# Optimization experiments

Measured on AMD Instinct MI355X. Metric: run time of the kernel, lower is better.

## Reference

```python
"""Hybrid bidirectional encoder trunk: DEPTH layers of a parallel-branch (Griffin-style gated merge) mixer followed by a dense SwiGLU FFN, with Gemma-2 sandwich RMSNorm around both sub-layers.

Mixer per layer (all branches read the same pre-normed input h):
  one combined input projection h @ w_in -> [q | k | v | convB | convC | convX | gate_attn | gate_conv]
  branch A: windowed GQA (|i-j| <= 128, bidirectional) with learned per-head sink logit, partial rotary
            (theta 500000, first quarter of each head dim), computed over banded 128-query blocks
  branch B: short gated conv  B * dwconv3_centred(C * X)
  each branch projected to D_MODEL, merged by per-channel sigmoid gates, then one output projection.
Inputs: x (BATCH, SEQ, D_MODEL) float32 plus stacked per-layer weights. Output: (BATCH, SEQ, D_MODEL).
"""
import jax, jax.numpy as jnp
from jax import lax
import numpy as np

D_MODEL = 1024
BATCH = 8
SEQ = 4096
DEPTH = 4

N_HEADS = 16
HEAD_DIM = D_MODEL // N_HEADS
N_KV_HEADS = 4
GROUP = N_HEADS // N_KV_HEADS
ROT_DIM = HEAD_DIM // 4
ROPE_THETA = 500000.0
WINDOW = 128
BLOCK = 128
CONV_WIDTH = D_MODEL
CONV_K = 3
D_FF = -(-8 * D_MODEL // (3 * 256)) * 256
Q_W = N_HEADS * HEAD_DIM
KV_W = N_KV_HEADS * HEAD_DIM
IN_COLS = Q_W + 2 * KV_W + 3 * CONV_WIDTH + 2 * D_MODEL
RMS_EPS = 1e-6
NEG_INF = -1e30


def rms_norm(x, g):
    xf = x.astype(jnp.float32)
    y = xf * lax.rsqrt(jnp.mean(xf * xf, axis=-1, keepdims=True) + RMS_EPS)
    return (y * g.astype(jnp.float32)).astype(x.dtype)


def rope_tables(seq):
    pos = jnp.arange(seq, dtype=jnp.float32)
    inv = jnp.power(ROPE_THETA, -jnp.arange(0, ROT_DIM, 2, dtype=jnp.float32) / ROT_DIM)
    ang = pos[:, None] * inv[None, :]
    return jnp.cos(ang), jnp.sin(ang)


def partial_rope(t, cos, sin):
    tf = t.astype(jnp.float32)
    half = ROT_DIM // 2
    x1, x2, rest = tf[..., :half], tf[..., half:ROT_DIM], tf[..., ROT_DIM:]
    c, s = cos[None, :, None, :], sin[None, :, None, :]
    out = jnp.concatenate([x1 * c - x2 * s, x2 * c + x1 * s, rest], axis=-1)
    return out.astype(t.dtype)


def band_attention(q, k, v, sink):
    b, s = q.shape[0], q.shape[1]
    nb = s // BLOCK
    qb = q.reshape(b, nb, BLOCK, N_KV_HEADS, GROUP, HEAD_DIM).transpose(1, 0, 2, 3, 4, 5)

    def windows(t):
        tp = jnp.pad(t, ((0, 0), (BLOCK, BLOCK), (0, 0), (0, 0)))
        tb = tp.reshape(b, nb + 2, BLOCK, N_KV_HEADS, HEAD_DIM)
        w = jnp.concatenate([tb[:, :-2], tb[:, 1:-1], tb[:, 2:]], axis=2)
        return w.transpose(1, 0, 2, 3, 4)

    kw, vw = windows(k), windows(v)
    blk = jnp.arange(nb)
    q_idx = blk[:, None] * BLOCK + jnp.arange(BLOCK)[None, :]
    k_idx = (blk[:, None] - 1) * BLOCK + jnp.arange(3 * BLOCK)[None, :]
    mask = ((jnp.abs(q_idx[:, :, None] - k_idx[:, None, :]) <= WINDOW)
            & (k_idx[:, None, :] >= 0) & (k_idx[:, None, :] < s))
    sink_f = sink.astype(jnp.float32).reshape(N_KV_HEADS, GROUP)[None, :, :, None, None]
    scale = HEAD_DIM ** -0.5

    def one_block(args):
        qi, ki, vi, mi = args
        sc = jnp.einsum('bqkgd,bskd->bkgqs', qi.astype(jnp.float32), ki.astype(jnp.float32)) * scale
        sc = jnp.where(mi[None, None, None], sc, NEG_INF)
        m = jnp.maximum(jnp.max(sc, axis=-1, keepdims=True), sink_f)
        p = jnp.exp(sc - m)
        denom = jnp.sum(p, axis=-1, keepdims=True) + jnp.exp(sink_f - m)
        o = jnp.einsum('bkgqs,bskd->bqkgd', p / denom, vi.astype(jnp.float32))
        return o.astype(qi.dtype)

    o = lax.map(one_block, (qb, kw, vw, mask))
    return o.transpose(1, 0, 2, 3, 4, 5).reshape(b, s, Q_W)


def short_conv(u, w):
    up = jnp.pad(u, ((0, 0), (1, 1), (0, 0)))
    return up[:, :-2] * w[0] + up[:, 1:-1] * w[1] + up[:, 2:] * w[2]


def setup_inputs(seed: int = 0) -> dict:
    key = jax.random.key(seed)
    ks = jax.random.split(key, 16)
    f32 = jnp.float32

    def nrm(k, shape, fan_in):
        return jax.random.normal(k, shape, f32) * (fan_in ** -0.5)

    def gain(k):
        return 1.0 + 0.05 * jax.random.normal(k, (DEPTH, D_MODEL), f32)

    return {
        "x": jax.random.normal(ks[0], (BATCH, SEQ, D_MODEL), f32),
        "g_pre_mix": gain(ks[1]),
        "w_in": nrm(ks[2], (DEPTH, D_MODEL, IN_COLS), D_MODEL),
        "attn_sink": 0.5 * jax.random.normal(ks[3], (DEPTH, N_HEADS), f32),
        "conv_w": nrm(ks[4], (DEPTH, CONV_K, CONV_WIDTH), CONV_K),
        "w_attn_proj": nrm(ks[5], (DEPTH, Q_W, D_MODEL), Q_W),
        "w_conv_proj": nrm(ks[6], (DEPTH, CONV_WIDTH, D_MODEL), CONV_WIDTH),
        "w_out": nrm(ks[7], (DEPTH, D_MODEL, D_MODEL), D_MODEL),
        "g_post_mix": gain(ks[8]),
        "g_pre_ffn": gain(ks[9]),
        "w_gate": nrm(ks[10], (DEPTH, D_MODEL, D_FF), D_MODEL),
        "w_up": nrm(ks[11], (DEPTH, D_MODEL, D_FF), D_MODEL),
        "w_down": nrm(ks[12], (DEPTH, D_FF, D_MODEL), D_FF),
        "g_post_ffn": gain(ks[13]),
    }


def reference(x, g_pre_mix, w_in, attn_sink, conv_w, w_attn_proj, w_conv_proj, w_out,
              g_post_mix, g_pre_ffn, w_gate, w_up, w_down, g_post_ffn):
    b, s, _ = x.shape
    cos, sin = rope_tables(s)
    splits = np.cumsum([Q_W, KV_W, KV_W, CONV_WIDTH, CONV_WIDTH, CONV_WIDTH, D_MODEL]).tolist()
    for l in range(DEPTH):
        h = rms_norm(x, g_pre_mix[l])
        z = h @ w_in[l]
        q, k, v, cb, cc, cx, ga, gb = jnp.split(z, splits, axis=-1)
        q = partial_rope(q.reshape(b, s, N_HEADS, HEAD_DIM), cos, sin)
        k = partial_rope(k.reshape(b, s, N_KV_HEADS, HEAD_DIM), cos, sin)
        v = v.reshape(b, s, N_KV_HEADS, HEAD_DIM)
        y_attn = band_attention(q, k, v, attn_sink[l]) @ w_attn_proj[l]
        y_conv = (cb * short_conv(cc * cx, conv_w[l])) @ w_conv_proj[l]
        mix = (jax.nn.sigmoid(ga) * y_attn + jax.nn.sigmoid(gb) * y_conv) @ w_out[l]
        x = x + rms_norm(mix, g_post_mix[l])
        h = rms_norm(x, g_pre_ffn[l])
        f = (jax.nn.silu(h @ w_gate[l]) * (h @ w_up[l])) @ w_down[l]
        x = x + rms_norm(f, g_post_ffn[l])
    return x
```

## Files before the change

### kernel.hip

```cpp
#include <hip/hip_runtime.h>
#include <hip/hip_cooperative_groups.h>
#include <cstdio>
#include <cstdint>
namespace cg = cooperative_groups;

#ifndef MK_MULTI
#define MK_MULTI 0
#endif

#define LAS __attribute__((address_space(3)))
typedef unsigned short bf16_t;
typedef short bf16x8 __attribute__((ext_vector_type(8)));
typedef float f32x4 __attribute__((ext_vector_type(4)));
typedef float f32x16 __attribute__((ext_vector_type(16)));
typedef unsigned u32x4 __attribute__((ext_vector_type(4)));
typedef unsigned u32x2 __attribute__((ext_vector_type(2)));

constexpr int BATCH = 8, SEQ = 4096, DM = 1024, DEPTH = 4, NH = 16, HD = 64, NKV = 4, DFF = 2816;
constexpr int T = BATCH * SEQ;
constexpr int INC = 6656;
constexpr int NGU = 2 * DFF;
constexpr float RMS_EPS = 1e-6f;
constexpr float LOG2E = 1.4426950408889634f;
constexpr float QSCALE = 0.125f * LOG2E;
constexpr int NWAVES = 8, NTHREADS = 512;
constexpr int LDS_BYTES = 131072;
constexpr int NPHASES = 1 + 8 * DEPTH;

constexpr size_t MiB = 1u << 20;
constexpr size_t WS_ROPE = 0;
constexpr size_t WS_W0 = 1 * MiB, WS_WSTRIDE = 36 * MiB;
constexpr size_t WS_H = 73 * MiB;
constexpr size_t WS_Z = 137 * MiB;
constexpr size_t ZQ = 0, ZK = 64 * MiB, ZV = 80 * MiB, ZCB = 96 * MiB, ZU = 160 * MiB, ZSGA = 224 * MiB, ZSGB = 288 * MiB;
constexpr size_t ZY = 0, ZACT = 128 * MiB;
constexpr size_t WS_END = WS_Z + 352 * MiB;
constexpr size_t WO_IN = 0, WO_A = (size_t)INC * DM, WO_C = WO_A + (size_t)DM * DM, WO_O = WO_C + (size_t)DM * DM,
                 WO_GU = WO_O + (size_t)DM * DM, WO_D = WO_GU + (size_t)NGU * DM, WO_END = WO_D + (size_t)DM * DFF;
static_assert(WO_END * 2 <= WS_WSTRIDE, "weight buffer");
static_assert(ZACT + (size_t)T * DFF * 2 <= 352 * MiB, "act overlay");

typedef float f32x2_t __attribute__((ext_vector_type(2))); typedef __bf16 bf16x2_t __attribute__((ext_vector_type(2)));
__device__ __forceinline__ unsigned cvt_pk_bf16(float lo, float hi) { const f32x2_t v = {lo, hi}; const bf16x2_t b = __builtin_convertvector(v, bf16x2_t); return __builtin_bit_cast(unsigned, b); }
__device__ __forceinline__ float bf_lo(unsigned u) { return __uint_as_float(u << 16); }
__device__ __forceinline__ float bf_hi(unsigned u) { return __uint_as_float(u & 0xffff0000u); }
__device__ __forceinline__ float fast_sigmoid(float g) { return __builtin_amdgcn_rcpf(1.0f + __builtin_amdgcn_exp2f(-g * LOG2E)); }
__device__ __forceinline__ float wave_sum(float v) {
#pragma unroll
    for (int o = 1; o < 64; o <<= 1) v += __shfl_xor(v, o);
    return v;
}

namespace pg8 {
constexpr int BM = 256, BK = 64, HALF = 128, HTB = HALF * BK * 2, STAGE_BYTES = 8 * HTB, NXCD = 8, WGM = 8;
__host__ __device__ __forceinline__ int lds_byte(int r, int c) { const int st = (r >> 4) * 2 + (c >> 5), rr = r & 15, cc = c & 31, ob = rr * 64 + cc * 2; return st * 1024 + (ob ^ (((ob >> 9) & 1) << 5)); }
__host__ __device__ __forceinline__ void stage_rc(int b, int& R, int& C) { const int st = b / 1024, sb = b % 1024, swz = sb ^ (((sb >> 9) & 1) << 5); R = (st >> 1) * 16 + swz / 64; C = (st & 1) * 32 + (swz % 64) / 2; }
__host__ __device__ __forceinline__ int perm32(int rho) { const int n = rho >> 4, i = rho & 15; return 8 * (i >> 2) + 4 * n + (i & 3); }

struct Unit { int pm, pn, kind; };
struct Order {
    int nM, nN, nwg, G, c;
    __device__ void init(int M, int N, int G_, int c_) { nM = M / BM; nN = N / BM; nwg = nM * nN; G = G_; c = c_; }
    __device__ bool tile(long L, int& pm, int& pn) const {
        if (L >= nwg) return false;
        int wgid = (int)L; { const int q = nwg / NXCD, r = nwg % NXCD, xcd = wgid % NXCD, off = wgid / NXCD; wgid = (xcd < r ? xcd * (q + 1) : r * (q + 1) + (xcd - r) * q) + off; }
        const int nig = WGM * nN, gid = wgid / nig, fm = gid * WGM, gsz = (nM - fm) < WGM ? (nM - fm) : WGM;
        pm = fm + ((wgid % nig) % gsz); pn = (wgid % nig) / gsz; return true;
    }
};
struct SchedG {
    Order o; const char* A; const char* Bt; size_t ta, tb;
    __device__ __forceinline__ bool next(int i, Unit& u) const { u.kind = 0; return o.tile((long)i * o.G + o.c, u.pm, u.pn); }
    __device__ __forceinline__ const char* aptr(const Unit& u) const { return A + (size_t)u.pm * ta; }
    __device__ __forceinline__ const char* bptr(const Unit& u) const { return Bt + (size_t)u.pn * tb; }
    __device__ __forceinline__ bool keep(const Unit&) const { return false; }
};
struct SchedPair {
    Order o; const char* A0; const char* A1; const char* B0; const char* B1; size_t ta, tb;
    __device__ __forceinline__ bool next(int i, Unit& u) const { u.kind = i & 1; return o.tile((long)(i >> 1) * o.G + o.c, u.pm, u.pn); }
    __device__ __forceinline__ const char* aptr(const Unit& u) const { return (u.kind ? A1 : A0) + (size_t)u.pm * ta; }
    __device__ __forceinline__ const char* bptr(const Unit& u) const { return (u.kind ? B1 : B0) + (size_t)u.pn * tb; }
    __device__ __forceinline__ bool keep(const Unit& u) const { return u.kind == 0; }
};

template <class Epi, class Sched, bool ALIGN_EPI, bool SP2>
__device__ __forceinline__ void gemm_phase(LAS unsigned char* lds, const int tid, const int K, const Sched& S, const Epi& E) {
    const int wid = __builtin_amdgcn_readfirstlane(tid >> 6), lane = tid & 63, wr = wid >> 2, wc = wid & 3, fr = lane & 15, fq = lane >> 4;
    const int nt = K / BK;
    unsigned voffA[2], voffB[2];
#pragma unroll
    for (int i = 0; i < 2; ++i) { int R, C; stage_rc(tid * 16 + i * 8192, R, C); const int Rb = Epi::PERM ? ((R & ~31) + perm32(R & 31)) : R;
        voffA[i] = (unsigned)(R * K + C) * 2u; voffB[i] = (unsigned)(Rb * K + C) * 2u; }
    const size_t kstep = (size_t)(BK * 2);
    const size_t hstep = (size_t)HALF * K * 2;
    const unsigned ldsw = (unsigned)wid * 1024u;
    const int aoff = lds_byte(wr * 64 + fr, fq * 8), boff = lds_byte(wc * 32 + fr, fq * 8);
#define PG8_SA(b, h) (((b) * 2 + (h)) * HTB)
#define PG8_SB(b, h) ((4 + (b) * 2 + (h)) * HTB)
#define PG8_STAGE(bufoff, gbase, voff) do { _Pragma("unroll") for (int _i = 0; _i < 2; ++_i) \
        __builtin_amdgcn_global_load_lds((const unsigned*)((const char*)(gbase) + (voff)[_i]), (LAS unsigned*)(lds + (bufoff) + ldsw + _i * 8192), 16, 0, 0); } while (0)
#define PG8_LDA(dst, b, h) do { _Pragma("unroll") for (int m = 0; m < 4; ++m) _Pragma("unroll") for (int k = 0; k < 2; ++k) dst[m][k] = *(const LAS bf16x8*)(lds + PG8_SA(b, h) + aoff + m * 2048 + k * 1024); } while (0)
#define PG8_LDB(dst, b, h) do { _Pragma("unroll") for (int n = 0; n < 2; ++n) _Pragma("unroll") for (int k = 0; k < 2; ++k) dst[n][k] = *(const LAS bf16x8*)(lds + PG8_SB(b, h) + boff + n * 2048 + k * 1024); } while (0)
#define PG8_MMA(ai, bj, At, Bt) do { __builtin_amdgcn_s_setprio(1); _Pragma("unroll") for (int m = 0; m < 4; ++m) _Pragma("unroll") for (int n = 0; n < 2; ++n) _Pragma("unroll") for (int k = 0; k < 2; ++k) \
        acc[ai][bj][m][n] = __builtin_amdgcn_mfma_f32_16x16x32_bf16(Bt[n][k], At[m][k], acc[ai][bj][m][n], 0, 0, 0); __builtin_amdgcn_s_setprio(0); } while (0)
#define PG8_WAIT_V(n) asm volatile("s_waitcnt vmcnt(" #n ")" ::: "memory")
#define PG8_WAIT_L(n) asm volatile("s_waitcnt lgkmcnt(" #n ")" ::: "memory")
#define PG8_BAR __builtin_amdgcn_s_barrier()
#define PG8_SCHED __builtin_amdgcn_sched_barrier(0)
    Unit cur, nxt; int ui = 0;
    if (!S.next(0, cur)) return;
    f32x4 acc[2][2][4][2];
#pragma unroll
// ... 190 lines not shown
struct EpiF32 {
    static constexpr bool PERM = false;
    float* Y;
    __device__ __forceinline__ void operator()(Acc& acc, const pg8::Unit& u, int wr, int wc, int fr, int fq) const {
        const int row0 = u.pm * 256 + wr * 64 + fr, col0 = u.pn * 256 + wc * 32 + 4 * fq;
#pragma unroll
        for (int ai = 0; ai < 2; ++ai)
#pragma unroll
            for (int m = 0; m < 4; ++m) { float* rowp = Y + (size_t)(row0 + ai * 128 + m * 16) * 1024 + col0;
#pragma unroll
                for (int bj = 0; bj < 2; ++bj)
#pragma unroll
                    for (int n = 0; n < 2; ++n) *(f32x4*)(rowp + bj * 128 + n * 16) = acc[ai][bj][m][n]; }
    }
};
struct EpiAct {
    static constexpr bool PERM = true;
    bf16_t* ACT;
    __device__ __forceinline__ void operator()(Acc& acc, const pg8::Unit& u, int wr, int wc, int fr, int fq) const {
        const int row0 = u.pm * 256 + wr * 64 + fr, col0 = u.pn * 128 + wc * 32 + 8 * fq;
#pragma unroll
        for (int ai = 0; ai < 2; ++ai)
#pragma unroll
            for (int m = 0; m < 4; ++m) {
                f32x4 v0, v1;
#pragma unroll
                for (int j = 0; j < 4; ++j) { const float g0 = acc[ai][0][m][0][j], g1 = acc[ai][0][m][1][j];
                    v0[j] = g0 * fast_sigmoid(g0) * acc[ai][1][m][0][j]; v1[j] = g1 * fast_sigmoid(g1) * acc[ai][1][m][1][j]; }
                store8(ACT + (size_t)(row0 + ai * 128 + m * 16) * DFF + col0, v0, v1);
            }
    }
};

__device__ __forceinline__ int qperm(int p) { return (p & 3) | ((p & 4) << 1) | ((p & 8) >> 1); }
__device__ __forceinline__ int win_src_col(int n) {
    if (n < 1280) { const int p = n & 63; return (n & ~63) + (p < 16 ? qperm(p) : p); }
    if (n < 2560) return n;
    if (n < 4608) { const int t = n - 2560, j = t >> 8, c = t & 255; return (c < 128) ? 2560 + 128 * j + c : 3584 + 128 * j + (c - 128); }
    return n;
}
__device__ __forceinline__ void transpose_item(const float* W, int K, int N, int srcc, bf16_t* WT, int n0, int k0, LAS float* scr, int lane) {
#pragma unroll 8
    for (int i = 0; i < 32; ++i) { const int kk = 2 * i + (lane >> 5); scr[kk * 33 + (lane & 31)] = W[(size_t)(k0 + kk) * N + srcc]; }
    asm volatile("s_waitcnt lgkmcnt(0)" ::: "memory");
    const int c = lane & 7;
#pragma unroll
    for (int j = 0; j < 4; ++j) { const int n = (lane >> 3) + 8 * j; const LAS float* s = scr + (8 * c) * 33 + n;
        u32x4 o; o.x = cvt_pk_bf16(s[0 * 33], s[1 * 33]); o.y = cvt_pk_bf16(s[2 * 33], s[3 * 33]); o.z = cvt_pk_bf16(s[4 * 33], s[5 * 33]); o.w = cvt_pk_bf16(s[6 * 33], s[7 * 33]);
        *(u32x4*)(WT + (size_t)(n0 + n) * K + k0 + 8 * c) = o; }
    asm volatile("s_waitcnt lgkmcnt(0)" ::: "memory");
}
__device__ __forceinline__ void convert_layer(const float* w_in, const float* w_attn, const float* w_conv, const float* w_out, const float* w_gate, const float* w_up, const float* w_down, bf16_t* wb, LAS unsigned char* lds, int gw, int ngw, int wave, int lane) {
    LAS float* scr = (LAS float*)(lds + wave * 8448);
    constexpr int I_IN = (DM / 64) * (INC / 32), I_SQ = (DM / 64) * (DM / 32), I_GU = (DM / 64) * (NGU / 32), I_D = (DFF / 64) * (DM / 32);
    constexpr int NITEMS = I_IN + 3 * I_SQ + I_GU + I_D;
    for (int it = gw; it < NITEMS; it += ngw) {
        int r = it;
        if (r < I_IN) { const int nb = r % (INC / 32), kb = r / (INC / 32); transpose_item(w_in, DM, INC, win_src_col(nb * 32 + (lane & 31)), wb + WO_IN, nb * 32, kb * 64, scr, lane); continue; } r -= I_IN;
        if (r < 3 * I_SQ) { const int which = r / I_SQ; r -= which * I_SQ; const int nb = r % (DM / 32), kb = r / (DM / 32);
            const float* src = which == 0 ? w_attn : (which == 1 ? w_conv : w_out);
            transpose_item(src, DM, DM, nb * 32 + (lane & 31), wb + WO_A + (size_t)which * DM * DM, nb * 32, kb * 64, scr, lane); continue; } r -= 3 * I_SQ;
        if (r < I_GU) { const int nb = r % (NGU / 32), kb = r / (NGU / 32); const int n0 = nb * 32, j = n0 >> 8, c = n0 & 255;
            const float* src = (c < 128) ? w_gate : w_up;
            transpose_item(src, DM, DFF, 128 * j + (c & 127) + (lane & 31), wb + WO_GU, n0, kb * 64, scr, lane); continue; } r -= I_GU;
        { const int nb = r % (DM / 32), kb = r / (DM / 32); transpose_item(w_down, DFF, DM, nb * 32 + (lane & 31), wb + WO_D, nb * 32, kb * 64, scr, lane); }
    }
}

__device__ __forceinline__ void rownorm_phase(const float* X, const float* g, bf16_t* Hout, int gw, int ngw, int lane) {
    f32x4 gv[4];
#pragma unroll
    for (int j = 0; j < 4; ++j) gv[j] = *(const f32x4*)(g + 4 * lane + 256 * j);
    for (int row = gw; row < T; row += ngw) {
        const float* xr = X + (size_t)row * DM + 4 * lane; f32x4 v[4]; float s = 0.f;
#pragma unroll
        for (int j = 0; j < 4; ++j) { v[j] = *(const f32x4*)(xr + 256 * j); s += (v[j][0] * v[j][0] + v[j][1] * v[j][1]) + (v[j][2] * v[j][2] + v[j][3] * v[j][3]); }
        const float rs = 1.0f / sqrtf(wave_sum(s) * (1.0f / DM) + RMS_EPS);
        bf16_t* hr = Hout + (size_t)row * DM + 4 * lane;
#pragma unroll
        for (int j = 0; j < 4; ++j) { const f32x4 o = v[j] * rs * gv[j]; u32x2 w; w.x = cvt_pk_bf16(o[0], o[1]); w.y = cvt_pk_bf16(o[2], o[3]); *(u32x2*)(hr + 256 * j) = w; }
    }
}
template <bool HASH>
__device__ __forceinline__ void rowpass_phase(const float* Y, const float* xbase, float* xout, bf16_t* Hout, const float* gpost, const float* gpre, int gw, int ngw, int lane) {
    f32x4 gp[4], gq[4];
#pragma unroll
    for (int j = 0; j < 4; ++j) { gp[j] = *(const f32x4*)(gpost + 4 * lane + 256 * j); gq[j] = HASH ? *(const f32x4*)(gpre + 4 * lane + 256 * j) : (f32x4){0.f, 0.f, 0.f, 0.f}; }
    for (int row = gw; row < T; row += ngw) {
        const size_t ro = (size_t)row * DM + 4 * lane;
        f32x4 y[4], x[4]; float s = 0.f;
#pragma unroll
        for (int j = 0; j < 4; ++j) { y[j] = *(const f32x4*)(Y + ro + 256 * j); x[j] = *(const f32x4*)(xbase + ro + 256 * j); s += (y[j][0] * y[j][0] + y[j][1] * y[j][1]) + (y[j][2] * y[j][2] + y[j][3] * y[j][3]); }
        const float rs = 1.0f / sqrtf(wave_sum(s) * (1.0f / DM) + RMS_EPS);
        float s2 = 0.f;
#pragma unroll
        for (int j = 0; j < 4; ++j) { x[j] = x[j] + y[j] * rs * gp[j]; *(f32x4*)(xout + ro + 256 * j) = x[j]; s2 += (x[j][0] * x[j][0] + x[j][1] * x[j][1]) + (x[j][2] * x[j][2] + x[j][3] * x[j][3]); }
        if (HASH) {
            const float rs2 = 1.0f / sqrtf(wave_sum(s2) * (1.0f / DM) + RMS_EPS);
#pragma unroll
            for (int j = 0; j < 4; ++j) { const f32x4 o = x[j] * rs2 * gq[j]; u32x2 w; w.x = cvt_pk_bf16(o[0], o[1]); w.y = cvt_pk_bf16(o[2], o[3]); *(u32x2*)(Hout + ro + 256 * j) = w; }
        }
    }
}

__device__ __forceinline__ void sincos_d(double x, double& s, double& c) {
    const double TWO_PI = 6.283185307179586476925286766559, INV_TWO_PI = 0.15915494309189533576888376337251;
    const double k = __builtin_rint(x * INV_TWO_PI); const double r = x - k * TWO_PI; const double r2 = r * r;
    double ts = 1.0, tc = 1.0;
#pragma unroll
    for (int i = 15; i >= 1; --i) { ts = 1.0 - ts * r2 / (double)((2 * i) * (2 * i + 1)); tc = 1.0 - tc * r2 / (double)((2 * i - 1) * (2 * i)); }
    s = ts * r; c = tc;
}
__device__ __forceinline__ void rope_table_phase(float* tab, int gt, int ngt) {
    for (int idx = gt; idx < SEQ * 8; idx += ngt) {
        const int pos = idx >> 3, i = idx & 7;
        float inv;
        switch (i) { case 0: inv = 1.0f; break; case 1: inv = 0.1939227432012558f; break; case 2: inv = 0.03760603070259094f; break; case 3: inv = 0.007292664609849453f; break;
                     case 4: inv = 0.0014142135623842478f; break; case 5: inv = 0.00027424818836152554f; break; case 6: inv = 5.318296098266728e-05f; break; default: inv = 1.0313386155758053e-05f; break; }
        const float ang = (float)pos * inv; double s, c; sincos_d((double)ang, s, c);
        tab[pos * 16 + i] = (float)c; tab[pos * 16 + 8 + i] = (float)s;
    }
}

constexpr int AT_KP = 144, AT_VP = 776, AT_KOFF = 0, AT_VOFF = 384 * AT_KP;
static_assert(AT_VOFF + 64 * AT_VP <= LDS_BYTES, "attention LDS");
template <int NX>
__device__ __forceinline__ void att_tile(LAS const unsigned char* kl, LAS const unsigned char* vl, const bf16x8 (&qr)[4], int jb, bool domask, int lo, unsigned range, int r, int h,
                                         float& m, float& l, f32x16& o0, f32x16& o1) {
    f32x16 p[2];
#pragma unroll
    for (int x = 0; x < NX; ++x) {
        LAS const unsigned char* kp = kl + (jb + 32 * x + r) * AT_KP + h * 16;
        f32x16 a = {};
#pragma unroll
        for (int d0 = 0; d0 < 4; ++d0) { const bf16x8 kf = *(LAS const bf16x8*)(kp + d0 * 32); a = __builtin_amdgcn_mfma_f32_32x32x16_bf16(kf, qr[d0], a, 0, 0, 0); }
        p[x] = a;
    }
    if (domask) {
        const int t = jb + 4 * h - lo;
#pragma unroll
        for (int x = 0; x < NX; ++x)
#pragma unroll
            for (int reg = 0; reg < 16; ++reg) { const int cst = 32 * x + (reg & 3) + 8 * (reg >> 2); if ((unsigned)(t + cst) > range) p[x][reg] = -INFINITY; }
    }
    float mx = p[0][0];
#pragma unroll
    for (int x = 0; x < NX; ++x)
#pragma unroll
        for (int reg = 0; reg < 16; ++reg) mx = fmaxf(mx, p[x][reg]);
    mx = fmaxf(mx, __shfl_xor(mx, 32));
    const float mn = fmaxf(m, mx);
    const float alpha = __builtin_amdgcn_exp2f(m - mn);
    m = mn; l *= alpha;
#pragma unroll
    for (int reg = 0; reg < 16; ++reg) { o0[reg] *= alpha; o1[reg] *= alpha; }
    float ls = 0.f;
#pragma unroll
    for (int x = 0; x < NX; ++x)
#pragma unroll
        for (int reg = 0; reg < 16; ++reg) { p[x][reg] = __builtin_amdgcn_exp2f(p[x][reg] - mn); ls += p[x][reg]; }
    l += ls;
#pragma unroll
    for (int x = 0; x < NX; ++x)
#pragma unroll
        for (int s = 0; s < 2; ++s) {
            u32x4 pw; pw.x = cvt_pk_bf16(p[x][8 * s + 0], p[x][8 * s + 1]); pw.y = cvt_pk_bf16(p[x][8 * s + 2], p[x][8 * s + 3]);
            pw.z = cvt_pk_bf16(p[x][8 * s + 4], p[x][8 * s + 5]); pw.w = cvt_pk_bf16(p[x][8 * s + 6], p[x][8 * s + 7]);
            const bf16x8 pf = __builtin_bit_cast(bf16x8, pw);
            LAS const unsigned char* vp = vl + r * AT_VP + (jb + 32 * x + 16 * s + 4 * h) * 2;
            { const u32x2 a = *(LAS const u32x2*)vp, b = *(LAS const u32x2*)(vp + 16); const u32x4 vw = (u32x4){a.x, a.y, b.x, b.y};
              o0 = __builtin_amdgcn_mfma_f32_32x32x16_bf16(__builtin_bit_cast(bf16x8, vw), pf, o0, 0, 0, 0); }
            { const u32x2 a = *(LAS const u32x2*)(vp + 32 * AT_VP), b = *(LAS const u32x2*)(vp + 32 * AT_VP + 16); const u32x4 vw = (u32x4){a.x, a.y, b.x, b.y};
              o1 = __builtin_amdgcn_mfma_f32_32x32x16_bf16(__builtin_bit_cast(bf16x8, vw), pf, o1, 0, 0, 0); }
        }
}
__device__ __forceinline__ void attn_unit(LAS unsigned char* lds, bf16_t* Q, const bf16_t* Kb, const bf16_t* Vb, const float* sink, int b, int kvh, int qb, int tid) {
    const int lane = tid & 63, w = __builtin_amdgcn_readfirstlane(tid >> 6), r = lane & 31, h = lane >> 5;
    const int q0 = qb * 128, ks = q0 - 128;
    {
        u32x4 kv[6], vv[6];
#pragma unroll
        for (int i = 0; i < 6; ++i) { const int chunk = tid + 512 * i, j = chunk >> 3, dch = chunk & 7, key = ks + j;
            kv[i] = (u32x4){0u, 0u, 0u, 0u}; vv[i] = (u32x4){0u, 0u, 0u, 0u};
            if (key >= 0 && key < SEQ) { const size_t g = ((size_t)(b * SEQ + key)) * 256 + kvh * 64 + dch * 8; kv[i] = *(const u32x4*)(Kb + g); vv[i] = *(const u32x4*)(Vb + g); } }
#pragma unroll
        for (int i = 0; i < 6; ++i) { const int chunk = tid + 512 * i, j = chunk >> 3, dch = chunk & 7;
            *(LAS u32x4*)(lds + AT_KOFF + j * AT_KP + dch * 16) = kv[i];
            LAS unsigned short* vt = (LAS unsigned short*)(lds + AT_VOFF + (dch * 8) * AT_VP + j * 2);
            vt[0 * (AT_VP / 2)] = (unsigned short)(vv[i].x & 0xffffu); vt[1 * (AT_VP / 2)] = (unsigned short)(vv[i].x >> 16);
            vt[2 * (AT_VP / 2)] = (unsigned short)(vv[i].y & 0xffffu); vt[3 * (AT_VP / 2)] = (unsigned short)(vv[i].y >> 16);
            vt[4 * (AT_VP / 2)] = (unsigned short)(vv[i].z & 0xffffu); vt[5 * (AT_VP / 2)] = (unsigned short)(vv[i].z >> 16);
            vt[6 * (AT_VP / 2)] = (unsigned short)(vv[i].w & 0xffffu); vt[7 * (AT_VP / 2)] = (unsigned short)(vv[i].w >> 16); }
    }
    __syncthreads();
    const int hq = kvh * 4 + (w >> 1);
    const float snk = sink[hq] * LOG2E;
    LAS const unsigned char* kl = lds + AT_KOFF; LAS const unsigned char* vl = lds + AT_VOFF;
    const bool edge = (qb == 0) || (qb == SEQ / 128 - 1);
    for (int rbi = 0; rbi < 2; ++rbi) {
        const int r0 = ((w & 1) * 2 + rbi) * 32;
        bf16_t* qrow = Q + ((size_t)(b * SEQ + q0 + r0 + r)) * 1024 + hq * 64;
        bf16x8 qr[4];
#pragma unroll
        for (int d0 = 0; d0 < 4; ++d0) qr[d0] = *(const bf16x8*)(qrow + 16 * d0 + 8 * h);
        float m = snk, l = (h == 0) ? 1.0f : 0.0f; f32x16 o0 = {}, o1 = {};
        const int jq = r0 + r;
        const int lo = max(jq, 128 - q0), hi = min(jq + 256, SEQ - 1 - q0 + 128);
        const unsigned range = (unsigned)(hi - lo);
        att_tile<2>(kl, vl, qr, r0, true, lo, range, r, h, m, l, o0, o1);
        att_tile<2>(kl, vl, qr, r0 + 64, edge, lo, range, r, h, m, l, o0, o1);
        att_tile<2>(kl, vl, qr, r0 + 128, edge, lo, range, r, h, m, l, o0, o1);
        att_tile<2>(kl, vl, qr, r0 + 192, edge, lo, range, r, h, m, l, o0, o1);
        att_tile<1>(kl, vl, qr, r0 + 256, true, lo, range, r, h, m, l, o0, o1);
        const float lt = l + __shfl_xor(l, 32); const float inv = 1.0f / lt;
#pragma unroll
        for (int g = 0; g < 4; ++g) {
            u32x2 w0, w1;
            w0.x = cvt_pk_bf16(o0[4 * g] * inv, o0[4 * g + 1] * inv); w0.y = cvt_pk_bf16(o0[4 * g + 2] * inv, o0[4 * g + 3] * inv);
            w1.x = cvt_pk_bf16(o1[4 * g] * inv, o1[4 * g + 1] * inv); w1.y = cvt_pk_bf16(o1[4 * g + 2] * inv, o1[4 * g + 3] * inv);
            *(u32x2*)(qrow + 8 * g + 4 * h) = w0; *(u32x2*)(qrow + 32 + 8 * g + 4 * h) = w1;
        }
    }
    __syncthreads();
}
__device__ __forceinline__ void conv_phase(bf16_t* CB, const bf16_t* U, const float* cw, int gw, int ngw, int lane) {
    for (int run = gw; run < (T / 16) * 2; run += ngw) {
        const int half = run & 1, row0 = (run >> 1) * 16, col = half * 512 + lane * 8, t0 = row0 & (SEQ - 1);
        float w0[8], w1[8], w2[8];
#pragma unroll
        for (int e = 0; e < 8; ++e) { w0[e] = cw[col + e]; w1[e] = cw[1024 + col + e]; w2[e] = cw[2048 + col + e]; }
        u32x4 up = (u32x4){0u, 0u, 0u, 0u}, uc, un;
        if (t0 > 0) up = *(const u32x4*)(U + (size_t)(row0 - 1) * 1024 + col);
        uc = *(const u32x4*)(U + (size_t)row0 * 1024 + col);
#pragma unroll 4
        for (int i = 0; i < 16; ++i) {
            const int row = row0 + i;
            un = (u32x4){0u, 0u, 0u, 0u};
            if (t0 + i + 1 < SEQ) un = *(const u32x4*)(U + (size_t)(row + 1) * 1024 + col);
            const u32x4 cbw = *(const u32x4*)(CB + (size_t)row * 1024 + col);
            u32x4 o;
#pragma unroll
            for (int e = 0; e < 4; ++e) {
                const float a = bf_lo(cbw[e]) * (w0[2 * e] * bf_lo(up[e]) + w1[2 * e] * bf_lo(uc[e]) + w2[2 * e] * bf_lo(un[e]));
                const float b = bf_hi(cbw[e]) * (w0[2 * e + 1] * bf_hi(up[e]) + w1[2 * e + 1] * bf_hi(uc[e]) + w2[2 * e + 1] * bf_hi(un[e]));
                o[e] = cvt_pk_bf16(a, b);
            }
            *(u32x4*)(CB + (size_t)row * 1024 + col) = o;
            up = uc; uc = un;
        }
    }
}

#define LAYER_W(l) in2 + (size_t)(l) * DM * INC, in5 + (size_t)(l) * DM * DM, in6 + (size_t)(l) * DM * DM, in7 + (size_t)(l) * DM * DM, in10 + (size_t)(l) * DM * DFF, in11 + (size_t)(l) * DM * DFF, in12 + (size_t)(l) * DFF * DM
__global__ void __launch_bounds__(NTHREADS, 2) fwd(const float* __restrict__ in0, const float* __restrict__ in1, const float* __restrict__ in2, const float* __restrict__ in3, const float* __restrict__ in4,
        const float* __restrict__ in5, const float* __restrict__ in6, const float* __restrict__ in7, const float* __restrict__ in8, const float* __restrict__ in9, const float* __restrict__ in10,
        const float* __restrict__ in11, const float* __restrict__ in12, const float* __restrict__ in13, float* out, unsigned char* wsp, int ph_lo, int ph_hi) {
    extern __shared__ __attribute__((aligned(16))) unsigned char lds_raw[];
    LAS unsigned char* lds = (LAS unsigned char*)lds_raw;
    cg::grid_group grid = cg::this_grid();
    for (int ph = ph_lo; ph < ph_hi; ++ph) {
        int tid = threadIdx.x; asm volatile("" : "+v"(tid));
        const int lane = tid & 63, wave = __builtin_amdgcn_readfirstlane(tid >> 6);
        int G = gridDim.x, bx = blockIdx.x; asm volatile("" : "+s"(G), "+s"(bx));
        const int gw = bx * NWAVES + wave, ngw = G * NWAVES;
        size_t zoff = 0; asm volatile("" : "+s"(zoff));
        unsigned char* ws = wsp + zoff;
        float* rope = (float*)(ws + WS_ROPE);
        bf16_t* Hb = (bf16_t*)(ws + WS_H);
        unsigned char* Z = ws + WS_Z;
        bf16_t *Qb = (bf16_t*)(Z + ZQ), *Kb = (bf16_t*)(Z + ZK), *Vb = (bf16_t*)(Z + ZV), *CBb = (bf16_t*)(Z + ZCB), *Ub = (bf16_t*)(Z + ZU), *SGAb = (bf16_t*)(Z + ZSGA), *SGBb = (bf16_t*)(Z + ZSGB);
        float* Yb = (float*)(Z + ZY); bf16_t* ACTb = (bf16_t*)(Z + ZACT);
        float* xout = out + zoff;
        if (ph == 0) {
            convert_layer(LAYER_W(0), (bf16_t*)(ws + WS_W0), lds, gw, ngw, wave, lane);
            rope_table_phase(rope, bx * NTHREADS + tid, G * NTHREADS);
            rownorm_phase(in0 + zoff, in1, Hb, gw, ngw, lane);
        } else {
            const int l = (ph - 1) >> 3, s = (ph - 1) & 7;
            const bf16_t* wb = (const bf16_t*)(ws + WS_W0 + (size_t)(l & 1) * WS_WSTRIDE);
            if (s == 0) {
                pg8::SchedG S; S.o.init(T, INC, G, bx); S.A = (const char*)Hb; S.Bt = (const char*)(wb + WO_IN); S.ta = (size_t)256 * DM * 2; S.tb = (size_t)256 * DM * 2;
                EpiIn E{Qb, Kb, Vb, CBb, Ub, SGAb, SGBb, rope};
                pg8::gemm_phase<EpiIn, pg8::SchedG, true, true>(lds, tid, DM, S, E);
            } else if (s == 1) {
                const float* sink = in3 + l * NH;
                for (int unit = bx; unit < BATCH * NKV * (SEQ / 128); unit += G) {
                    const int qb = unit & 31, kvh = (unit >> 5) & 3, b = unit >> 7;
                    attn_unit(lds, Qb, Kb, Vb, sink, b, kvh, qb, tid);
                }
                conv_phase(CBb, Ub, in4 + (size_t)l * 3 * DM, gw, ngw, lane);
            } else if (s == 2) {
                pg8::SchedPair S; S.o.init(T, DM, G, bx); S.A0 = (const char*)Qb; S.A1 = (const char*)CBb; S.B0 = (const char*)(wb + WO_A); S.B1 = (const char*)(wb + WO_C);
                S.ta = (size_t)256 * DM * 2; S.tb = (size_t)256 * DM * 2;
                EpiMix E{SGAb, SGBb, Hb};
                pg8::gemm_phase<EpiMix, pg8::SchedPair, true, true>(lds, tid, DM, S, E);
            } else if (s == 3 || s == 6) {
                pg8::SchedG S; S.o.init(T, DM, G, bx);
                const int K = (s == 3) ? DM : DFF;
                S.A = (s == 3) ? (const char*)Hb : (const char*)ACTb; S.Bt = (const char*)(wb + ((s == 3) ? WO_O : WO_D)); S.ta = (size_t)256 * K * 2; S.tb = (size_t)256 * K * 2;
                EpiF32 E{Yb};
                pg8::gemm_phase<EpiF32, pg8::SchedG, true, true>(lds, tid, K, S, E);
            } else if (s == 4) {
                rowpass_phase<true>(Yb, (l == 0) ? in0 : (const float*)xout, xout, Hb, in8 + l * DM, in9 + l * DM, gw, ngw, lane);
                if (l + 1 < DEPTH) convert_layer(LAYER_W(l + 1), (bf16_t*)(ws + WS_W0 + (size_t)((l + 1) & 1) * WS_WSTRIDE), lds, gw, ngw, wave, lane);
            } else if (s == 5) {
                pg8::SchedG S; S.o.init(T, NGU, G, bx); S.A = (const char*)Hb; S.Bt = (const char*)(wb + WO_GU); S.ta = (size_t)256 * DM * 2; S.tb = (size_t)256 * DM * 2;
                EpiAct E{ACTb};
                pg8::gemm_phase<EpiAct, pg8::SchedG, true, true>(lds, tid, DM, S, E);
            } else {
                if (l + 1 < DEPTH) rowpass_phase<true>(Yb, xout, xout, Hb, in13 + l * DM, in1 + (l + 1) * DM, gw, ngw, lane);
                else rowpass_phase<false>(Yb, xout, xout, Hb, in13 + l * DM, in1, gw, ngw, lane);
            }
        }
        if (ph + 1 < ph_hi) grid.sync();
    }
}

extern "C" void kernel_launch(void* const* d_in, const int* in_sizes, int n_in, void* d_out, int out_size, void* d_ws, size_t ws_size, hipStream_t stream) {
    static int grid = 0;
    if (grid == 0) {
        if (n_in != 14 || in_sizes[0] != T * DM || out_size != T * DM || ws_size < WS_END) { fprintf(stderr, "kernel_launch: unexpected shapes / workspace (%d inputs, ws %zu)\n", n_in, ws_size); grid = -1; return; }
        int dev = 0, cus = 0, per_cu = 0;
        if (hipGetDevice(&dev) != hipSuccess || hipDeviceGetAttribute(&cus, hipDeviceAttributeMultiprocessorCount, dev) != hipSuccess) { grid = -1; return; }
        if (hipFuncSetAttribute((const void*)fwd, hipFuncAttributeMaxDynamicSharedMemorySize, LDS_BYTES) != hipSuccess) { fprintf(stderr, "kernel_launch: hipFuncSetAttribute failed\n"); grid = -1; return; }
        if (hipOccupancyMaxActiveBlocksPerMultiprocessor(&per_cu, (const void*)fwd, NTHREADS, LDS_BYTES) != hipSuccess || per_cu < 1) { fprintf(stderr, "kernel_launch: occupancy query failed (%d)\n", per_cu); (void)hipGetLastError(); per_cu = 1; }
        grid = cus * per_cu;
    }
    if (grid < 0) return;
    const float* in[14];
    for (int i = 0; i < 14; ++i) in[i] = (const float*)d_in[i];
    float* outp = (float*)d_out; unsigned char* wsp = (unsigned char*)d_ws;
#if MK_MULTI
    for (int ph = 0; ph < NPHASES; ++ph)
        hipLaunchKernelGGL(fwd, dim3(grid), dim3(NTHREADS), LDS_BYTES, stream, in[0], in[1], in[2], in[3], in[4], in[5], in[6], in[7], in[8], in[9], in[10], in[11], in[12], in[13], outp, wsp, ph, ph + 1);
#else
    int ph_lo = 0, ph_hi = NPHASES;
    void* args[] = {&in[0], &in[1], &in[2], &in[3], &in[4], &in[5], &in[6], &in[7], &in[8], &in[9], &in[10], &in[11], &in[12], &in[13], &outp, &wsp, &ph_lo, &ph_hi};
    hipError_t e = hipLaunchCooperativeKernel((const void*)fwd, dim3(grid), dim3(NTHREADS), args, LDS_BYTES, stream);
    if (e != hipSuccess) fprintf(stderr, "kernel_launch: cooperative launch failed: %s (grid %d)\n", hipGetErrorString(e), grid);
#endif
}
```

Baseline: 6.617 ms.

## Replace cooperative grid sync with hierarchical per-XCD atomic barrier plus probe switches

Swaps the cooperative-groups grid.sync between phases (after the first) for a two-level barrier in workspace memory. Blocks first count arrivals per XCD, then one leader per XCD joins a top-level counter, with s_sleep spinning and a timeout escape. It also adds compile-time probe macros that can remap or disable phase stores for timing, but they are no-ops by default. The change adds a memset launch each call and 256 bytes of LDS per block, and the hand-rolled fences and timeouts add correctness risk.

```diff
diff --git a/kernel.hip b/kernel.hip
--- a/kernel.hip
+++ b/kernel.hip
@@ -4,6 +4,16 @@
 #include <cstdint>
 namespace cg = cooperative_groups;
 
+#ifndef PROBE_TAB
+#define PROBE_TAB 0x76543210ull
+#define PROBE_N 8
+#endif
+#ifndef PROBE_SYNC2
+#define PROBE_SYNC2 0
+#endif
+#ifndef PROBE_PART
+#define PROBE_PART 3
+#endif
 #ifndef MK_MULTI
 #define MK_MULTI 0
 #endif
@@ -24,10 +34,12 @@
 constexpr float LOG2E = 1.4426950408889634f;
 constexpr float QSCALE = 0.125f * LOG2E;
 constexpr int NWAVES = 8, NTHREADS = 512;
-constexpr int LDS_BYTES = 131072;
-constexpr int NPHASES = 1 + 8 * DEPTH;
+constexpr int LDS_MISC = 131072;
+constexpr int LDS_BYTES = 131072 + 256;
+constexpr int NPHASES = 1 + PROBE_N * DEPTH;
 
 constexpr size_t MiB = 1u << 20;
+constexpr size_t WS_BAR = 512 * 1024, WS_BAR_BYTES = 16384;
 constexpr size_t WS_ROPE = 0;
 constexpr size_t WS_W0 = 1 * MiB, WS_WSTRIDE = 36 * MiB;
 constexpr size_t WS_H = 73 * MiB;
@@ -384,7 +396,7 @@
     }
 }
 template <bool HASH>
-__device__ __forceinline__ void rowpass_phase(const float* Y, const float* xbase, float* xout, bf16_t* Hout, const float* gpost, const float* gpre, int gw, int ngw, int lane) {
+__device__ __forceinline__ void rowpass_phase(const float* Y, const float* xbase, float* xout, bf16_t* Hout, const float* gpost, const float* gpre, int gw, int ngw, int lane, bool st_ok) {
     f32x4 gp[4], gq[4];
 #pragma unroll
     for (int j = 0; j < 4; ++j) { gp[j] = *(const f32x4*)(gpost + 4 * lane + 256 * j); gq[j] = HASH ? *(const f32x4*)(gpre + 4 * lane + 256 * j) : (f32x4){0.f, 0.f, 0.f, 0.f}; }
@@ -396,11 +408,11 @@
         const float rs = 1.0f / sqrtf(wave_sum(s) * (1.0f / DM) + RMS_EPS);
         float s2 = 0.f;
 #pragma unroll
-        for (int j = 0; j < 4; ++j) { x[j] = x[j] + y[j] * rs * gp[j]; *(f32x4*)(xout + ro + 256 * j) = x[j]; s2 += (x[j][0] * x[j][0] + x[j][1] * x[j][1]) + (x[j][2] * x[j][2] + x[j][3] * x[j][3]); }
+        for (int j = 0; j < 4; ++j) { x[j] = x[j] + y[j] * rs * gp[j]; if (st_ok) *(f32x4*)(xout + ro + 256 * j) = x[j]; s2 += (x[j][0] * x[j][0] + x[j][1] * x[j][1]) + (x[j][2] * x[j][2] + x[j][3] * x[j][3]); }
         if (HASH) {
             const float rs2 = 1.0f / sqrtf(wave_sum(s2) * (1.0f / DM) + RMS_EPS);
 #pragma unroll
-            for (int j = 0; j < 4; ++j) { const f32x4 o = x[j] * rs2 * gq[j]; u32x2 w; w.x = cvt_pk_bf16(o[0], o[1]); w.y = cvt_pk_bf16(o[2], o[3]); *(u32x2*)(Hout + ro + 256 * j) = w; }
+            for (int j = 0; j < 4; ++j) { const f32x4 o = x[j] * rs2 * gq[j]; u32x2 w; w.x = cvt_pk_bf16(o[0], o[1]); w.y = cvt_pk_bf16(o[2], o[3]); if (st_ok) *(u32x2*)(Hout + ro + 256 * j) = w; }
         }
     }
 }
@@ -476,7 +488,7 @@
               o1 = __builtin_amdgcn_mfma_f32_32x32x16_bf16(__builtin_bit_cast(bf16x8, vw), pf, o1, 0, 0, 0); }
         }
 }
-__device__ __forceinline__ void attn_unit(LAS unsigned char* lds, bf16_t* Q, const bf16_t* Kb, const bf16_t* Vb, const float* sink, int b, int kvh, int qb, int tid) {
+__device__ __forceinline__ void attn_unit(LAS unsigned char* lds, bf16_t* Q, const bf16_t* Kb, const bf16_t* Vb, const float* sink, int b, int kvh, int qb, int tid, bool st_ok) {
     const int lane = tid & 63, w = __builtin_amdgcn_readfirstlane(tid >> 6), r = lane & 31, h = lane >> 5;
     const int q0 = qb * 128, ks = q0 - 128;
     {
@@ -520,12 +532,12 @@
             u32x2 w0, w1;
             w0.x = cvt_pk_bf16(o0[4 * g] * inv, o0[4 * g + 1] * inv); w0.y = cvt_pk_bf16(o0[4 * g + 2] * inv, o0[4 * g + 3] * inv);
             w1.x = cvt_pk_bf16(o1[4 * g] * inv, o1[4 * g + 1] * inv); w1.y = cvt_pk_bf16(o1[4 * g + 2] * inv, o1[4 * g + 3] * inv);
-            *(u32x2*)(qrow + 8 * g + 4 * h) = w0; *(u32x2*)(qrow + 32 + 8 * g + 4 * h) = w1;
+            if (st_ok) { *(u32x2*)(qrow + 8 * g + 4 * h) = w0; *(u32x2*)(qrow + 32 + 8 * g + 4 * h) = w1; }
         }
     }
     __syncthreads();
 }
-__device__ __forceinline__ void conv_phase(bf16_t* CB, const bf16_t* U, const float* cw, int gw, int ngw, int lane) {
+__device__ __forceinline__ void conv_phase(bf16_t* CB, const bf16_t* U, const float* cw, int gw, int ngw, int lane, bool st_ok) {
     for (int run = gw; run < (T / 16) * 2; run += ngw) {
         const int half = run & 1, row0 = (run >> 1) * 16, col = half * 512 + lane * 8, t0 = row0 & (SEQ - 1);
         float w0[8], w1[8], w2[8];
@@ -547,11 +559,80 @@
                 const float b = bf_hi(cbw[e]) * (w0[2 * e + 1] * bf_hi(up[e]) + w1[2 * e + 1] * bf_hi(uc[e]) + w2[2 * e + 1] * bf_hi(un[e]));
                 o[e] = cvt_pk_bf16(a, b);
             }
-            *(u32x4*)(CB + (size_t)row * 1024 + col) = o;
+            if (st_ok) *(u32x4*)(CB + (size_t)row * 1024 + col) = o;
             up = uc; uc = un;
         }
     }
 }
+
+#define XB_TMO      128
+#define XB_XCNT(j)  (256  + 64 * (j))
+#define XB_XSUB(j)  (1280 + 64 * (j))
+#define XB_XGEN(j)  (2304 + 64 * (j))
+#define XB_TOP      3328
+#define XB_TOPGEN   3392
+#define XCD_BAR_WORDS 3456
+#define XB_SPIN_CAP (1u << 18)
+
+__device__ __forceinline__ unsigned xb_ld(unsigned* p)              { return __hip_atomic_load(p, __ATOMIC_RELAXED, __HIP_MEMORY_SCOPE_AGENT); }
+__device__ __forceinline__ unsigned xb_add(unsigned* p, unsigned v) { return __hip_atomic_fetch_add(p, v, __ATOMIC_RELAXED, __HIP_MEMORY_SCOPE_AGENT); }
+__device__ __forceinline__ unsigned xb_xcc_id() { return (unsigned)__builtin_amdgcn_s_getreg((3 << 11) | 20) & 0xFu; }
+#define XB_SPIN(cond, bar) do { unsigned _sp = 0; while (cond) { __builtin_amdgcn_s_sleep(1); \
+    if ((++_sp & 255u) == 0u) { if (xb_ld(&(bar)[XB_TMO])) break; if (_sp > XB_SPIN_CAP) { atomicAdd(&(bar)[XB_TMO], 1u); break; } } } } while (0)
+
+struct XcdBarrier {
+    unsigned* bar; unsigned x;
+    volatile LAS unsigned* st;
+};
+
+__device__ __forceinline__ XcdBarrier xcd_barrier_post(unsigned* bar, volatile LAS unsigned* st) {
+    XcdBarrier b; b.bar = bar; b.x = xb_xcc_id(); b.st = st;
+    if (threadIdx.x == 0) (void)xb_add(&bar[XB_XCNT(b.x)], 1u);
+    return b;
+}
+__device__ __forceinline__ void xcd_barrier_complete(unsigned* bar, unsigned x, unsigned& nloc, unsigned& nx) {
+    const unsigned G = gridDim.x * gridDim.y * gridDim.z;
+    unsigned sum, cnt, mine, sp = 0u;
+    for (;;) {
+        sum = 0u; cnt = 0u; mine = 0u;
+#pragma unroll
+        for (unsigned j = 0; j < 16; ++j) { const unsigned c = xb_ld(&bar[XB_XCNT(j)]); sum += c; cnt += (c > 0u) ? 1u : 0u; mine = (j == x) ? c : mine; }
+        if (sum == G) break;
+        __builtin_amdgcn_s_sleep(1);
+        if ((++sp & 255u) == 0u) { if (xb_ld(&bar[XB_TMO])) break; if (sp > XB_SPIN_CAP) { atomicAdd(&bar[XB_TMO], 1u); break; } }
+    }
+    nloc = mine > 0u ? mine : 1u; nx = cnt > 0u ? cnt : 1u;
+}
+
+__device__ __forceinline__ void xcd_barrier(const XcdBarrier& b) {
+    asm volatile("s_waitcnt vmcnt(0)" ::: "memory");
+    __syncthreads();
+    if (threadIdx.x == 0) {
+        unsigned* bar = b.bar;
+        __builtin_amdgcn_s_waitcnt(0);
+        unsigned nloc = b.st[0], nx = b.st[1];
+        if (nloc == 0u) { xcd_barrier_complete(bar, b.x, nloc, nx); b.st[0] = nloc; b.st[1] = nx; }
+        const unsigned old = xb_add(&bar[XB_XSUB(b.x)], 1u);
+        const unsigned gen = old / nloc;
+        if (old + 1u == (gen + 1u) * nloc) {
+            __builtin_amdgcn_fence(__ATOMIC_RELEASE, "agent");
+            asm volatile("s_waitcnt vmcnt(0)" ::: "memory");
+            const unsigned og = xb_add(&bar[XB_TOP], 1u);
+            const unsigned tg = og / nx;
+            if (og + 1u == (tg + 1u) * nx) xb_add(&bar[XB_TOPGEN], 1u);
+            else XB_SPIN(xb_ld(&bar[XB_TOPGEN]) == tg, bar);
+            __builtin_amdgcn_fence(__ATOMIC_ACQUIRE, "agent");
+            xb_add(&bar[XB_XGEN(b.x)], 1u);
+            asm volatile("s_waitcnt vmcnt(0)" ::: "memory");
+        } else {
+            XB_SPIN(xb_ld(&bar[XB_XGEN(b.x)]) == gen, bar);
+            __builtin_amdgcn_fence(__ATOMIC_ACQUIRE, "agent");
+            asm volatile("s_waitcnt vmcnt(0)" ::: "memory");
+        }
+    }
+    __syncthreads();
+}
+
 
 #define LAYER_W(l) in2 + (size_t)(l) * DM * INC, in5 + (size_t)(l) * DM * DM, in6 + (size_t)(l) * DM * DM, in7 + (size_t)(l) * DM * DM, in10 + (size_t)(l) * DM * DFF, in11 + (size_t)(l) * DM * DFF, in12 + (size_t)(l) * DFF * DM
 __global__ void __launch_bounds__(NTHREADS, 2) fwd(const float* __restrict__ in0, const float* __restrict__ in1, const float* __restrict__ in2, const float* __restrict__ in3, const float* __restrict__ in4,
@@ -560,6 +641,10 @@
     extern __shared__ __attribute__((aligned(16))) unsigned char lds_raw[];
     LAS unsigned char* lds = (LAS unsigned char*)lds_raw;
     cg::grid_group grid = cg::this_grid();
+    volatile LAS unsigned* misc = (volatile LAS unsigned*)(lds + LDS_MISC);
+    if (threadIdx.x < 64) misc[threadIdx.x] = 0u;
+    __syncthreads();
+    XcdBarrier xbar = xcd_barrier_post((unsigned*)(wsp + WS_BAR), misc);
     for (int ph = ph_lo; ph < ph_hi; ++ph) {
         int tid = threadIdx.x; asm volatile("" : "+v"(tid));
         const int lane = tid & 63, wave = __builtin_amdgcn_readfirstlane(tid >> 6);
@@ -578,7 +663,8 @@
             rope_table_phase(rope, bx * NTHREADS + tid, G * NTHREADS);
             rownorm_phase(in0 + zoff, in1, Hb, gw, ngw, lane);
         } else {
-            const int l = (ph - 1) >> 3, s = (ph - 1) & 7;
+            const int l = (ph - 1) / PROBE_N; const int code = (int)((PROBE_TAB >> (4 * ((ph - 1) % PROBE_N))) & 0xFull); const int s = code & 7;
+            const bool st_ok = ((code & 8) == 0) || (ph_hi < 0);
             const bf16_t* wb = (const bf16_t*)(ws + WS_W0 + (size_t)(l & 1) * WS_WSTRIDE);
             if (s == 0) {
                 pg8::SchedG S; S.o.init(T, INC, G, bx); S.A = (const char*)Hb; S.Bt = (const char*)(wb + WO_IN); S.ta = (size_t)256 * DM * 2; S.tb = (size_t)256 * DM * 2;
@@ -586,11 +672,11 @@
                 pg8::gemm_phase<EpiIn, pg8::SchedG, true, true>(lds, tid, DM, S, E);
             } else if (s == 1) {
                 const float* sink = in3 + l * NH;
-                for (int unit = bx; unit < BATCH * NKV * (SEQ / 128); unit += G) {
+                if (st_ok || (PROBE_PART & 1)) for (int unit = bx; unit < BATCH * NKV * (SEQ / 128); unit += G) {
                     const int qb = unit & 31, kvh = (unit >> 5) & 3, b = unit >> 7;
-                    attn_unit(lds, Qb, Kb, Vb, sink, b, kvh, qb, tid);
+                    attn_unit(lds, Qb, Kb, Vb, sink, b, kvh, qb, tid, st_ok);
                 }
-                conv_phase(CBb, Ub, in4 + (size_t)l * 3 * DM, gw, ngw, lane);
+                if (st_ok || (PROBE_PART & 2)) conv_phase(CBb, Ub, in4 + (size_t)l * 3 * DM, gw, ngw, lane, st_ok);
             } else if (s == 2) {
                 pg8::SchedPair S; S.o.init(T, DM, G, bx); S.A0 = (const char*)Qb; S.A1 = (const char*)CBb; S.B0 = (const char*)(wb + WO_A); S.B1 = (const char*)(wb + WO_C);
                 S.ta = (size_t)256 * DM * 2; S.tb = (size_t)256 * DM * 2;
@@ -603,18 +689,18 @@
                 EpiF32 E{Yb};
                 pg8::gemm_phase<EpiF32, pg8::SchedG, true, true>(lds, tid, K, S, E);
             } else if (s == 4) {
-                rowpass_phase<true>(Yb, (l == 0) ? in0 : (const float*)xout, xout, Hb, in8 + l * DM, in9 + l * DM, gw, ngw, lane);
-                if (l + 1 < DEPTH) convert_layer(LAYER_W(l + 1), (bf16_t*)(ws + WS_W0 + (size_t)((l + 1) & 1) * WS_WSTRIDE), lds, gw, ngw, wave, lane);
+                rowpass_phase<true>(Yb, (l == 0) ? in0 : (const float*)xout, xout, Hb, in8 + l * DM, in9 + l * DM, gw, ngw, lane, st_ok);
+                if (st_ok && l + 1 < DEPTH) convert_layer(LAYER_W(l + 1), (bf16_t*)(ws + WS_W0 + (size_t)((l + 1) & 1) * WS_WSTRIDE), lds, gw, ngw, wave, lane);
             } else if (s == 5) {
                 pg8::SchedG S; S.o.init(T, NGU, G, bx); S.A = (const char*)Hb; S.Bt = (const char*)(wb + WO_GU); S.ta = (size_t)256 * DM * 2; S.tb = (size_t)256 * DM * 2;
                 EpiAct E{ACTb};
                 pg8::gemm_phase<EpiAct, pg8::SchedG, true, true>(lds, tid, DM, S, E);
             } else {
-                if (l + 1 < DEPTH) rowpass_phase<true>(Yb, xout, xout, Hb, in13 + l * DM, in1 + (l + 1) * DM, gw, ngw, lane);
-                else rowpass_phase<false>(Yb, xout, xout, Hb, in13 + l * DM, in1, gw, ngw, lane);
+                if (l + 1 < DEPTH) rowpass_phase<true>(Yb, xout, xout, Hb, in13 + l * DM, in1 + (l + 1) * DM, gw, ngw, lane, st_ok);
+                else rowpass_phase<false>(Yb, xout, xout, Hb, in13 + l * DM, in1, gw, ngw, lane, st_ok);
             }
         }
-        if (ph + 1 < ph_hi) grid.sync();
+        if (ph + 1 < ph_hi) { if (ph == ph_lo) grid.sync(); else xcd_barrier(xbar); if (PROBE_SYNC2) xcd_barrier(xbar); }
     }
 }
 
@@ -629,6 +715,7 @@
         grid = cus * per_cu;
     }
     if (grid < 0) return;
+    if (hipMemsetAsync((char*)d_ws + WS_BAR, 0, WS_BAR_BYTES, stream) != hipSuccess) { fprintf(stderr, "kernel_launch: memset failed\n"); return; }
     const float* in[14];
     for (int i = 0; i < 14; ++i) in[i] = (const float*)d_in[i];
     float* outp = (float*)d_out; unsigned char* wsp = (unsigned char*)d_ws;
```

Result: faster. 6.085 ms (-8.0%).
